# Optimization experiments

Measured on AMD Instinct MI355X. Metric: run time of the kernel, lower is better.

The kernel has to match this reference:

```python
"""Hybrid streaming-encoder trunk: DEPTH post-norm (DeepNorm) layers, each with
(1) a parallel-branch token mixer (stick-breaking attention branch + S5 diagonal
state-space branch, Griffin-style per-channel sigmoid-gated merge, one output
projection) and (2) a dense SwiGLU channel mixer; every sub-layer is modulated
by a per-sequence conditioning vector through adaLN shift / scale / gate.

Inputs:  x (BATCH, SEQ, D_MODEL) float32, c (BATCH, D_MODEL) float32, plus the
         per-layer parameters stacked along a leading DEPTH axis.
Output:  (BATCH, SEQ, D_MODEL).
"""
import math
import jax, jax.numpy as jnp
from jax import lax

D_MODEL = 1024
BATCH = 4
SEQ = 8192
DEPTH = 2

CHUNK = 64
Q_BLOCK = 128
SB_HEADS = 8
SB_HEAD_DIM = 64
SB_WIDTH = SB_HEADS * SB_HEAD_DIM
SSM_WIDTH = D_MODEL // 2
SSM_GROUP = 16
SSM_GROUPS = SSM_WIDTH // SSM_GROUP
SSM_STATE = 64
DT_MIN = 1e-3
DT_MAX = 1e-1
FFN_HIDDEN = ((8 * D_MODEL // 3 + 255) // 256) * 256
IN_SPLITS = (SB_WIDTH, 2 * SB_WIDTH, 3 * SB_WIDTH, 3 * SB_WIDTH + SSM_WIDTH,
             3 * SB_WIDTH + SSM_WIDTH + D_MODEL)
IN_COLS = 3 * SB_WIDTH + SSM_WIDTH + 2 * D_MODEL
N_MOD = 6
DEEPNORM_ALPHA = (2 * DEPTH) ** 0.25
DEEPNORM_BETA = (8 * DEPTH) ** -0.25
LN_EPS = 1e-5


def _normalize(x):
    """Parameter-free LayerNorm, statistics in float32."""
    xf = x.astype(jnp.float32)
    mu = jnp.mean(xf, axis=-1, keepdims=True)
    var = jnp.mean(jnp.square(xf - mu), axis=-1, keepdims=True)
    return ((xf - mu) * lax.rsqrt(var + LN_EPS)).astype(x.dtype)


def _layer_norm(x, g, b):
    return _normalize(x) * g + b


def stick_breaking_attention(q, k, v):
    """q, k, v: (B, S, H, Dh). Strictly causal stick-breaking attention.
    beta[t,s] = sigmoid(q_t.k_s / sqrt(Dh));
    A[t,s] = beta[t,s] * prod_{s<j<t} (1 - beta[t,j]), in log space.
    Returns (B, S, H*Dh)."""
    b, s, h, dh = q.shape
    nb = s // Q_BLOCK
    f32 = jnp.float32
    qb = q.astype(f32).reshape(b, nb, Q_BLOCK, h, dh).transpose(1, 0, 3, 2, 4)
    kt = k.astype(f32).transpose(0, 2, 1, 3)
    vt = v.astype(f32).transpose(0, 2, 1, 3)
    key_pos = jnp.arange(s, dtype=jnp.int32)
    scale = 1.0 / math.sqrt(dh)

    def one_block(args):
        q_blk, blk = args
        q_pos = blk * Q_BLOCK + jnp.arange(Q_BLOCK, dtype=jnp.int32)
        z = jnp.einsum('bhqd,bhkd->bhqk', q_blk, kt) * scale
        causal = key_pos[None, :] < q_pos[:, None]
        log_beta = jax.nn.log_sigmoid(z)
        log_one_minus = jnp.where(causal, log_beta - z, 0.0)
        after = lax.cumsum(log_one_minus, axis=3, reverse=True) - log_one_minus
        w = jnp.where(causal, jnp.exp(log_beta + after), 0.0)
        return jnp.einsum('bhqk,bhkd->bhqd', w, vt)

    out = lax.map(one_block, (qb, jnp.arange(nb, dtype=jnp.int32)))
    return out.transpose(1, 0, 3, 2, 4).reshape(b, s, h * dh).astype(v.dtype)


def s5_branch(u, a_re, a_im, log_dt, b_re, b_im, c_re, c_im, d_skip, w_glu, b_glu):
    """u: (B, S, SSM_WIDTH). Grouped MIMO diagonal complex SSM (S5), ZOH,
    scanned forward in time chunk by chunk (associative scan inside a chunk,
    carried state across chunks), then y = Re(C h) + D u, GELU, GLU."""
    f32 = jnp.float32
    c64 = jnp.complex64
    bsz, s, _ = u.shape
    n_chunks = s // CHUNK
    uf = u.astype(f32)
    lam = lax.complex(a_re.astype(f32), a_im.astype(f32))
    dt = jnp.exp(log_dt.astype(f32))[:, None]
    lam_dt = lam * dt
    lam_bar = jnp.exp(lam_dt)
    b_mat = lax.complex(b_re.astype(f32), b_im.astype(f32))
    b_bar = ((lam_bar - 1.0) / lam)[..., None] * b_mat
    c_mat = lax.complex(c_re.astype(f32), c_im.astype(f32))
    steps = jnp.arange(1, CHUNK + 1, dtype=f32)
    powers = jnp.exp(lam_dt[None] * steps[:, None, None].astype(c64))
    a_seq = jnp.broadcast_to(lam_bar[None, None], (CHUNK, bsz, SSM_GROUPS, SSM_STATE))

    u_chunks = uf.reshape(bsz, n_chunks, CHUNK, SSM_GROUPS, SSM_GROUP).transpose(1, 2, 0, 3, 4)

    def combine(left, right):
        a_l, b_l = left
        a_r, b_r = right
        return a_r * a_l, a_r * b_l + b_r

    def step(state, u_c):
        bu = jnp.einsum('gpc,lbgc->lbgp', b_bar, u_c.astype(c64))
        _, h_loc = lax.associative_scan(combine, (a_seq, bu), axis=0)
        h = h_loc + powers[:, None] * state[None]
        y = jnp.einsum('gcp,lbgp->lbgc', c_mat, h).real
        return h[-1], y

    state0 = jnp.zeros((bsz, SSM_GROUPS, SSM_STATE), c64)
    _, ys = lax.scan(step, state0, u_chunks)
    y = ys.transpose(2, 0, 1, 3, 4).reshape(bsz, s, SSM_WIDTH)
    y = y + d_skip.astype(f32) * uf
    y = jax.nn.gelu(y)
    y = y * jax.nn.sigmoid(y @ w_glu.astype(f32) + b_glu.astype(f32))
    return y.astype(u.dtype)


def token_mixer(h, w_in, w_sb_up, a_re, a_im, log_dt, b_re, b_im, c_re, c_im,
                d_skip, w_glu, b_glu, w_ssm_up, w_out):
    """Parallel branches on the same modulated input h (B,S,D)."""
    bsz, s, _ = h.shape
    proj = h @ w_in
    q, k, v, u, g_sb, g_ssm = jnp.split(proj, IN_SPLITS, axis=-1)
    shp = (bsz, s, SB_HEADS, SB_HEAD_DIM)
    y_sb = stick_breaking_attention(q.reshape(shp), k.reshape(shp), v.reshape(shp)) @ w_sb_up
    y_ssm = s5_branch(u, a_re, a_im, log_dt, b_re, b_im, c_re, c_im,
                      d_skip, w_glu, b_glu) @ w_ssm_up
    merged = jax.nn.sigmoid(g_sb) * y_sb + jax.nn.sigmoid(g_ssm) * y_ssm
    return merged @ w_out


def swiglu_ffn(h, w_ffn_in, w_ffn_out):
    gate, up = jnp.split(h @ w_ffn_in, 2, axis=-1)
    return (jax.nn.silu(gate) * up) @ w_ffn_out


def setup_inputs(seed: int = 0) -> dict:
    key = jax.random.key(seed)
    ks = jax.random.split(key, 32)
    f32 = jnp.float32

    def nrm(k, shape, scale):
        return jax.random.normal(k, shape, f32) * scale

    G, P, Cg = SSM_GROUPS, SSM_STATE, SSM_GROUP
    n = jnp.arange(P, dtype=f32)
    return {
        "x": nrm(ks[0], (BATCH, SEQ, D_MODEL), 1.0),
        "c": nrm(ks[1], (BATCH, D_MODEL), 1.0),
        "w_ada": nrm(ks[2], (DEPTH, D_MODEL, N_MOD * D_MODEL), 0.5 * D_MODEL ** -0.5),
        "b_ada": nrm(ks[3], (DEPTH, N_MOD * D_MODEL), 0.02),
        "w_in": nrm(ks[4], (DEPTH, D_MODEL, IN_COLS), D_MODEL ** -0.5),
        "w_sb_up": nrm(ks[5], (DEPTH, SB_WIDTH, D_MODEL), SB_WIDTH ** -0.5),
        "ssm_a_re": -0.5 + nrm(ks[6], (DEPTH, G, P), 0.01),
        "ssm_a_im": math.pi * n + nrm(ks[7], (DEPTH, G, P), 0.01),
        "ssm_log_dt": jax.random.uniform(ks[8], (DEPTH, G), f32,
                                         math.log(DT_MIN), math.log(DT_MAX)),
        "ssm_b_re": nrm(ks[9], (DEPTH, G, P, Cg), (2 * Cg) ** -0.5),
        "ssm_b_im": nrm(ks[10], (DEPTH, G, P, Cg), (2 * Cg) ** -0.5),
        "ssm_c_re": nrm(ks[11], (DEPTH, G, Cg, P), P ** -0.5),
        "ssm_c_im": nrm(ks[12], (DEPTH, G, Cg, P), P ** -0.5),
        "ssm_d": 1.0 + nrm(ks[13], (DEPTH, SSM_WIDTH), 0.1),
        "w_glu": nrm(ks[14], (DEPTH, SSM_WIDTH, SSM_WIDTH), SSM_WIDTH ** -0.5),
        "b_glu": nrm(ks[15], (DEPTH, SSM_WIDTH), 0.02),
        "w_ssm_up": nrm(ks[16], (DEPTH, SSM_WIDTH, D_MODEL), SSM_WIDTH ** -0.5),
        "w_out": nrm(ks[17], (DEPTH, D_MODEL, D_MODEL), D_MODEL ** -0.5 * DEEPNORM_BETA),
        "ln1_g": 1.0 + nrm(ks[18], (DEPTH, D_MODEL), 0.02),
        "ln1_b": nrm(ks[19], (DEPTH, D_MODEL), 0.02),
        "w_ffn_in": nrm(ks[20], (DEPTH, D_MODEL, 2 * FFN_HIDDEN), D_MODEL ** -0.5),
        "w_ffn_out": nrm(ks[21], (DEPTH, FFN_HIDDEN, D_MODEL), FFN_HIDDEN ** -0.5 * DEEPNORM_BETA),
        "ln2_g": 1.0 + nrm(ks[22], (DEPTH, D_MODEL), 0.02),
        "ln2_b": nrm(ks[23], (DEPTH, D_MODEL), 0.02),
    }


def reference(x, c, w_ada, b_ada, w_in, w_sb_up, ssm_a_re, ssm_a_im, ssm_log_dt,
              ssm_b_re, ssm_b_im, ssm_c_re, ssm_c_im, ssm_d, w_glu, b_glu,
              w_ssm_up, w_out, ln1_g, ln1_b, w_ffn_in, w_ffn_out, ln2_g, ln2_b):
    c_act = jax.nn.silu(c)
    for l in range(DEPTH):
        mod = c_act @ w_ada[l] + b_ada[l]
        sh_m, sc_m, g_m, sh_f, sc_f, g_f = [m[:, None, :] for m in jnp.split(mod, N_MOD, axis=-1)]
        h = _normalize(x) * (1.0 + sc_m) + sh_m
        y = token_mixer(h, w_in[l], w_sb_up[l], ssm_a_re[l], ssm_a_im[l], ssm_log_dt[l],
                        ssm_b_re[l], ssm_b_im[l], ssm_c_re[l], ssm_c_im[l], ssm_d[l],
                        w_glu[l], b_glu[l], w_ssm_up[l], w_out[l])
        x = _layer_norm(DEEPNORM_ALPHA * x + (1.0 + g_m) * y, ln1_g[l], ln1_b[l])
        h = _normalize(x) * (1.0 + sc_f) + sh_f
        y = swiglu_ffn(h, w_ffn_in[l], w_ffn_out[l])
        x = _layer_norm(DEEPNORM_ALPHA * x + (1.0 + g_f) * y, ln2_g[l], ln2_b[l])
    return x
```

## Files before the change

### kernel.hip

```cpp
#include <hip/hip_runtime.h>
#include <hip/hip_cooperative_groups.h>
#include <cstdio>
#include <cstdint>
namespace cg = cooperative_groups;

#define LAS __attribute__((address_space(3)))
typedef _Float16 f16;
typedef _Float16 f16x8 __attribute__((ext_vector_type(8)));
typedef _Float16 f16x4 __attribute__((ext_vector_type(4)));
typedef float f32x4 __attribute__((ext_vector_type(4)));
typedef float f32x16 __attribute__((ext_vector_type(16)));

constexpr int D = 1024, NB = 4, SEQ = 8192, M = NB * SEQ, NMOD = 6 * D;
constexpr int INC = 4096, FH = 2816;
constexpr float ALPHA = 1.41421356237309515f;
constexpr float LN_EPS = 1e-5f;
constexpr size_t MiB = 1u << 20;
constexpr size_t WS_WL = 29 * MiB;
constexpr size_t W_IN = 0, W_SBUP = 8 * MiB, W_GLU = 9 * MiB, W_SSMUP = 9 * MiB + MiB / 2, W_OUT = 10 * MiB + MiB / 2, W_FIN = 12 * MiB + MiB / 2, W_FOUT = 23 * MiB + MiB / 2;
constexpr size_t WS_SSM = 58 * MiB, WS_SSML = 10 * MiB + MiB / 2;
constexpr size_t S_TW = 0, S_W1 = 6 * MiB, S_KD = 10 * MiB;
constexpr size_t WS_MOD = 79 * MiB;
constexpr size_t MOD_BYTES = 2 * 4 * 6144 * 4;
constexpr size_t WS_XN = 80 * MiB;
constexpr size_t WS_Q = 144 * MiB, WS_K = 176 * MiB, WS_VT = 208 * MiB, WS_UG = 240 * MiB, WS_SG = 288 * MiB, WS_O = 416 * MiB, WS_S = 448 * MiB, WS_YS = 480 * MiB;
constexpr size_t WS_S5 = WS_Q, WS_TMP = WS_K, WS_MRG = WS_O;
constexpr size_t WS_H = 144 * MiB, WS_R2 = 320 * MiB;
constexpr size_t WS_NEED = 512 * MiB;
constexpr int LDS_BYTES = 147456;

namespace pg8 {
constexpr int BM = 256, BK = 64, HALF = 128, HTB = HALF * BK * 2, NXCD = 8, WGM = 8;
__host__ __device__ __forceinline__ int lds_byte(int r, int c) { const int st = (r >> 4) * 2 + (c >> 5), rr = r & 15, cc = c & 31, ob = rr * 64 + cc * 2; return st * 1024 + (ob ^ (((ob >> 9) & 1) << 5)); }
__host__ __device__ __forceinline__ void stage_rc(int b, int& R, int& C) { const int st = b / 1024, sb = b % 1024, swz = sb ^ (((sb >> 9) & 1) << 5); R = (st >> 1) * 16 + swz / 64; C = (st & 1) * 32 + (swz % 64) / 2; }

struct Unit { int pm, pn; };
struct Gemm { const f16* A; const f16* Bt; int K, lda, ldb; };

struct StaticOrder {
    int nM, nN, nwg, G, c;
    __device__ void init(int M_, int N_, int G_, int c_) { nM = M_ / BM; nN = N_ / BM; nwg = nM * nN; G = G_; c = c_; }
    __device__ bool next(int i, Unit& u) const {
        const long L = (long)i * G + c; if (L >= nwg) return false;
        int wgid = (int)L; { const int q = nwg / NXCD, r = nwg % NXCD, xcd = wgid % NXCD, off = wgid / NXCD; wgid = (xcd < r ? xcd * (q + 1) : r * (q + 1) + (xcd - r) * q) + off; }
        const int nig = WGM * nN, gid = wgid / nig, fm = gid * WGM, gsz = (nM - fm) < WGM ? (nM - fm) : WGM;
        u.pm = fm + ((wgid % nig) % gsz); u.pn = (wgid % nig) / gsz; return true;
    }
};
struct GroupOrder {
    int G, c;
    __device__ bool next(int i, Unit& u) const { const int L = i * G + c; if (L >= 256) return false; u.pm = L; u.pn = L >> 3; return true; }
};

template <class Epi, class Sched, bool ALIGN_EPI>
__device__ __forceinline__ void gemm_phase(LAS unsigned char* lds, const Gemm g, const Sched& S, const Epi& E, int wid_in) {
    int tid = (wid_in << 6) | (int)__builtin_amdgcn_mbcnt_hi(~0u, __builtin_amdgcn_mbcnt_lo(~0u, 0u)); asm volatile("" : "+v"(tid));
    const int wid = __builtin_amdgcn_readfirstlane(tid >> 6), lane = tid & 63, wr = wid >> 2, wc = wid & 3, fr = lane & 15, fq = lane >> 4;
    const int K = g.K, nt = K / BK;
    unsigned voffA[2], voffB[2];
#pragma unroll
    for (int i = 0; i < 2; ++i) { int R, C; stage_rc(tid * 16 + i * 8192, R, C);
        voffA[i] = (unsigned)(R * g.lda + C) * 2u; voffB[i] = (unsigned)(R * g.ldb + C) * 2u; }
    const size_t kstep = (size_t)(BK * 2);
    const size_t hstepA = (size_t)HALF * g.lda * 2, hstepB = (size_t)HALF * g.ldb * 2;
    const size_t tstepA = 2 * hstepA, tstepB = 2 * hstepB;
    const unsigned ldsw = (unsigned)wid * 1024u;
    const int aoff = lds_byte(wr * 64 + fr, fq * 8), boff = lds_byte(wc * 32 + fr, fq * 8);
#define PG8_SA(b, h) (((b) * 2 + (h)) * HTB)
#define PG8_SB(b, h) ((4 + (b) * 2 + (h)) * HTB)
#define PG8_STAGE(bufoff, gbase, voff) do { _Pragma("unroll") for (int _i = 0; _i < 2; ++_i) \
        __builtin_amdgcn_global_load_lds((const unsigned*)((const char*)(gbase) + (voff)[_i]), (LAS unsigned*)(lds + (bufoff) + ldsw + _i * 8192), 16, 0, 0); } while (0)
#define PG8_LDA(dst, b, h) do { _Pragma("unroll") for (int m = 0; m < 4; ++m) _Pragma("unroll") for (int k = 0; k < 2; ++k) dst[m][k] = *(const LAS f16x8*)(lds + PG8_SA(b, h) + aoff + m * 2048 + k * 1024); } while (0)
#define PG8_LDB(dst, b, h) do { _Pragma("unroll") for (int n = 0; n < 2; ++n) _Pragma("unroll") for (int k = 0; k < 2; ++k) dst[n][k] = *(const LAS f16x8*)(lds + PG8_SB(b, h) + boff + n * 2048 + k * 1024); } while (0)
#define PG8_MMA(ai, bj, At, Bt) do { __builtin_amdgcn_s_setprio(1); _Pragma("unroll") for (int m = 0; m < 4; ++m) _Pragma("unroll") for (int n = 0; n < 2; ++n) _Pragma("unroll") for (int k = 0; k < 2; ++k) \
        acc[ai][bj][m][n] = __builtin_amdgcn_mfma_f32_16x16x32_f16(Bt[n][k], At[m][k], acc[ai][bj][m][n], 0, 0, 0); __builtin_amdgcn_s_setprio(0); } while (0)
#define PG8_WAIT_V(n) asm volatile("s_waitcnt vmcnt(" #n ")" ::: "memory")
#define PG8_WAIT_L(n) asm volatile("s_waitcnt lgkmcnt(" #n ")" ::: "memory")
#define PG8_BAR __builtin_amdgcn_s_barrier()
#define PG8_SCHED __builtin_amdgcn_sched_barrier(0)
    Unit cur, nxt; int ui = 0;
    if (!S.next(0, cur)) return;
    f32x4 acc[2][2][4][2];
#pragma unroll
    for (int a = 0; a < 2; ++a)
#pragma unroll
        for (int b = 0; b < 2; ++b)
#pragma unroll
            for (int m = 0; m < 4; ++m)
#pragma unroll
                for (int n = 0; n < 2; ++n) acc[a][b][m][n] = (f32x4){0.f, 0.f, 0.f, 0.f};
    f16x8 At[4][2], B0[2][2], B1[2][2];
    const char* cA = (const char*)g.A + (size_t)cur.pm * tstepA; const char* cB = (const char*)g.Bt + (size_t)cur.pn * tstepB;
    PG8_STAGE(PG8_SB(0, 0), cB, voffB); PG8_STAGE(PG8_SB(0, 1), cB + hstepB, voffB); PG8_STAGE(PG8_SA(0, 0), cA, voffA); PG8_STAGE(PG8_SA(0, 1), cA + hstepA, voffA);
    if (wr == 1) PG8_BAR;
    PG8_WAIT_V(2); PG8_BAR;
    PG8_STAGE(PG8_SB(1, 0), cB + kstep, voffB); PG8_STAGE(PG8_SA(1, 0), cA + kstep, voffA); PG8_STAGE(PG8_SB(1, 1), cB + hstepB + kstep, voffB);
    PG8_WAIT_V(6); PG8_BAR;
    for (;;) {
        const bool has_next = S.next(ui + 1, nxt);
        const char* nA = has_next ? (const char*)g.A + (size_t)nxt.pm * tstepA : cA; const char* nB = has_next ? (const char*)g.Bt + (size_t)nxt.pn * tstepB : cB;
        for (int t = 0; t < nt; t += 2) {
            const bool last = (t == nt - 2);
            const char* a1 = cA + (size_t)(t + 1) * kstep;
            const char* a2 = last ? nA : cA + (size_t)(t + 2) * kstep; const char* b2 = last ? nB : cB + (size_t)(t + 2) * kstep;
            const char* a3 = a2 + kstep; const char* b3 = b2 + kstep;
            PG8_LDB(B0, 0, 0); PG8_LDB(B1, 0, 1); PG8_SCHED; PG8_LDA(At, 0, 0); PG8_STAGE(PG8_SA(1, 1), a1 + hstepA, voffA);
            PG8_WAIT_V(8); PG8_WAIT_L(0); PG8_BAR; PG8_MMA(0, 0, At, B0); PG8_MMA(0, 1, At, B1); PG8_BAR; PG8_SCHED;
            PG8_LDA(At, 0, 1); PG8_STAGE(PG8_SB(0, 0), b2, voffB); PG8_STAGE(PG8_SB(0, 1), b2 + hstepB, voffB); PG8_STAGE(PG8_SA(0, 0), a2, voffA);
            PG8_WAIT_V(8); PG8_WAIT_L(0); PG8_BAR; PG8_MMA(1, 0, At, B0); PG8_MMA(1, 1, At, B1); PG8_BAR; PG8_SCHED;
            PG8_LDB(B0, 1, 0); PG8_LDB(B1, 1, 1); PG8_SCHED; PG8_LDA(At, 1, 0); PG8_STAGE(PG8_SA(0, 1), a2 + hstepA, voffA);
            PG8_WAIT_V(8); PG8_WAIT_L(0); PG8_BAR; PG8_MMA(0, 0, At, B0); PG8_MMA(0, 1, At, B1); PG8_BAR; PG8_SCHED;
            PG8_LDA(At, 1, 1); PG8_STAGE(PG8_SB(1, 0), b3, voffB); PG8_STAGE(PG8_SB(1, 1), b3 + hstepB, voffB); PG8_STAGE(PG8_SA(1, 0), a3, voffA);
// ... 257 lines not shown
                const float a3 = off, a2 = a3 + z1[r + 3], a1 = a2 + z1[r + 2], a0 = a1 + z1[r + 1];
                e1[r] = __expf(e1[r] + a0); e1[r + 1] = __expf(e1[r + 1] + a1); e1[r + 2] = __expf(e1[r + 2] + a2); e1[r + 3] = __expf(e1[r + 3] + a3);
            }
        }
        carry += tot;
#pragma unroll
        for (int j = 0; j < 4; ++j) {
            f16x8 wb;
#pragma unroll
            for (int i = 0; i < 8; ++i) wb[i] = (f16)((j < 2) ? e0[8 * (j & 1) + i] : e1[8 * (j & 1) + i]);
            const f16* vp = vbase + k0 + 16 * j;
            const f16x4 va0 = *(const f16x4*)(vp), va1 = *(const f16x4*)(vp + 8);
            const f16x4 vb0 = *(const f16x4*)(vp + (size_t)32 * SEQ), vb1 = *(const f16x4*)(vp + (size_t)32 * SEQ + 8);
            f16x8 fa, fb;
#pragma unroll
            for (int i = 0; i < 4; ++i) { fa[i] = va0[i]; fa[4 + i] = va1[i]; fb[i] = vb0[i]; fb[4 + i] = vb1[i]; }
            o0 = __builtin_amdgcn_mfma_f32_32x32x16_f16(fa, wb, o0, 0, 0, 0);
            o1 = __builtin_amdgcn_mfma_f32_32x32x16_f16(fb, wb, o1, 0, 0, 0);
        }
        if (__all(carry < -104.0f)) break;
    }
    f16* op = O + (rowbase + tq) * 512 + h * 64 + 4 * hi;
#pragma unroll
    for (int g = 0; g < 4; ++g) {
        f32x4 a, c;
#pragma unroll
        for (int j = 0; j < 4; ++j) { a[j] = o0[4 * g + j]; c[j] = o1[4 * g + j]; }
        *(f16x4*)(op + 8 * g) = cvt4(a); *(f16x4*)(op + 32 + 8 * g) = cvt4(c);
    }
}

__device__ __forceinline__ void row_stats(const f32x4 (&v)[4], float& mean, float& rstd) {
    float s = 0.f;
#pragma unroll
    for (int j = 0; j < 4; ++j) s += (v[j][0] + v[j][1]) + (v[j][2] + v[j][3]);
    mean = wave_sum(s) * (1.f / D);
    float q = 0.f;
#pragma unroll
    for (int j = 0; j < 4; ++j) { const f32x4 d = v[j] - mean; q += (d[0] * d[0] + d[1] * d[1]) + (d[2] * d[2] + d[3] * d[3]); }
    rstd = 1.0f / sqrtf(wave_sum(q) * (1.f / D) + LN_EPS);
}
__device__ __forceinline__ void row_mod(const float* xrow, const float* sh, const float* sc, f16* orow, int lane) {
    f32x4 v[4];
#pragma unroll
    for (int j = 0; j < 4; ++j) v[j] = *(const f32x4*)(xrow + 4 * lane + 256 * j);
    float mean, rstd; row_stats(v, mean, rstd);
#pragma unroll
    for (int j = 0; j < 4; ++j) { const int c = 4 * lane + 256 * j; const f32x4 s1 = *(const f32x4*)(sc + c) + 1.0f, s0 = *(const f32x4*)(sh + c);
        *(f16x4*)(orow + c) = cvt4((v[j] - mean) * rstd * s1 + s0); }
}
__device__ __forceinline__ void row_ln2(const float* rrow, const float* lg, const float* lb, float* xout, bool wh, const float* sh, const float* sc, f16* orow, int lane) {
    f32x4 v[4];
#pragma unroll
    for (int j = 0; j < 4; ++j) v[j] = *(const f32x4*)(rrow + 4 * lane + 256 * j);
    float mean, rstd; row_stats(v, mean, rstd);
#pragma unroll
    for (int j = 0; j < 4; ++j) { const int c = 4 * lane + 256 * j; v[j] = (v[j] - mean) * rstd * *(const f32x4*)(lg + c) + *(const f32x4*)(lb + c);
        *(f32x4*)(xout + c) = v[j]; }
    if (wh) {
        row_stats(v, mean, rstd);
#pragma unroll
        for (int j = 0; j < 4; ++j) { const int c = 4 * lane + 256 * j; const f32x4 s1 = *(const f32x4*)(sc + c) + 1.0f, s0 = *(const f32x4*)(sh + c);
            *(f16x4*)(orow + c) = cvt4((v[j] - mean) * rstd * s1 + s0); }
    }
}

__device__ __forceinline__ void transpose_item(const float* W, int K, int N, f16* WT, int mode, LAS float* scr, int item, int lane) {
    const int nblk = N / 32, kb = item / nblk, nb = item % nblk, k0 = 64 * kb, n0 = 32 * nb;
#pragma unroll 8
    for (int i = 0; i < 32; ++i) { const int kk = 2 * i + (lane >> 5); scr[kk * 33 + (lane & 31)] = W[(size_t)(k0 + kk) * N + n0 + (lane & 31)]; }
    asm volatile("s_waitcnt lgkmcnt(0)" ::: "memory");
    const int c = lane & 7;
#pragma unroll
    for (int j = 0; j < 4; ++j) { const int n = (lane >> 3) + 8 * j; const LAS float* s = scr + (8 * c) * 33 + n;
        f16x8 o;
#pragma unroll
        for (int e = 0; e < 8; ++e) o[e] = (f16)s[e * 33];
        const int nn = n0 + n; int drow = nn;
        if (mode == 1) { const int hh = nn < FH ? nn : nn - FH; drow = (hh >> 7) * 256 + (nn < FH ? 0 : 128) + (hh & 127); }
        *(f16x8*)(WT + (size_t)drow * K + k0 + 8 * c) = o; }
    asm volatile("s_waitcnt lgkmcnt(0)" ::: "memory");
}

struct Args { const float* in[24]; float* out; unsigned char* ws; };
enum { I_X = 0, I_C, I_WADA, I_BADA, I_WIN, I_WSBUP, I_ARE, I_AIM, I_LOGDT, I_BRE, I_BIM, I_CRE, I_CIM, I_DSKIP, I_WGLU, I_BGLU, I_WSSMUP, I_WOUT, I_LN1G, I_LN1B, I_WFIN, I_WFOUT, I_LN2G, I_LN2B };

template <class T> __device__ __forceinline__ T* opq(T* p) { asm volatile("" : "+s"(p)); return p; }
#define PHASE_BEGIN unsigned char* ws = opq(a.ws); float* DOUT = opq(a.out); int wv_ = wave_s; asm volatile("" : "+s"(wv_)); int tid = (wv_ << 6) | (int)__builtin_amdgcn_mbcnt_hi(~0u, __builtin_amdgcn_mbcnt_lo(~0u, 0u)); asm volatile("" : "+v"(tid)); \
    const int lane = tid & 63, wave = __builtin_amdgcn_readfirstlane(tid >> 6), gw = bid * 8 + wave, gtid = bid * 512 + tid; (void)lane; (void)wave; (void)gw; (void)gtid; (void)DOUT; (void)ws;

__global__ void __launch_bounds__(512, 2) mk_fwd(Args a) {
    extern __shared__ __attribute__((aligned(16))) unsigned char lds_raw[];
    LAS unsigned char* lds = (LAS unsigned char*)lds_raw;
    cg::grid_group grid = cg::this_grid();
    const int G = gridDim.x, bid = blockIdx.x, NGW = G * 8, NT = G * 512;
    const int wave_s = __builtin_amdgcn_readfirstlane((int)threadIdx.x >> 6);

    {
        PHASE_BEGIN
        float* mod = (float*)(ws + WS_MOD);
        LAS float* scr = (LAS float*)(lds + wave * 16384);
        constexpr int I0 = 16 * 128, I1 = 8 * 32, I2 = 8 * 16, I3 = 8 * 32, I4 = 16 * 32, I5 = 16 * 176, I6 = 44 * 32, IL = I0 + I1 + I2 + I3 + I4 + I5 + I6;
        for (int it = gw; it < 2 * IL; it += NGW) {
            const int l = it / IL; int r = it % IL; unsigned char* wl = ws + (size_t)l * WS_WL;
            if (r < I0) { transpose_item(a.in[I_WIN] + (size_t)l * D * INC, D, INC, (f16*)(wl + W_IN), 0, scr, r, lane); continue; } r -= I0;
            if (r < I1) { transpose_item(a.in[I_WSBUP] + (size_t)l * 512 * D, 512, D, (f16*)(wl + W_SBUP), 0, scr, r, lane); continue; } r -= I1;
            if (r < I2) { transpose_item(a.in[I_WGLU] + (size_t)l * 512 * 512, 512, 512, (f16*)(wl + W_GLU), 0, scr, r, lane); continue; } r -= I2;
            if (r < I3) { transpose_item(a.in[I_WSSMUP] + (size_t)l * 512 * D, 512, D, (f16*)(wl + W_SSMUP), 0, scr, r, lane); continue; } r -= I3;
            if (r < I4) { transpose_item(a.in[I_WOUT] + (size_t)l * D * D, D, D, (f16*)(wl + W_OUT), 0, scr, r, lane); continue; } r -= I4;
            if (r < I5) { transpose_item(a.in[I_WFIN] + (size_t)l * D * 2 * FH, D, 2 * FH, (f16*)(wl + W_FIN), 1, scr, r, lane); continue; } r -= I5;
            transpose_item(a.in[I_WFOUT] + (size_t)l * FH * D, FH, D, (f16*)(wl + W_FOUT), 0, scr, r, lane);
        }
        for (int it = gw; it < 1536; it += NGW) {
            const int l = it / 768, r = it % 768, jb = r >> 3, kc = r & 7, j = jb * 64 + lane;
            const float* w = a.in[I_WADA] + (size_t)l * D * NMOD + (size_t)(kc * 128) * NMOD + j;
            const float* cc = a.in[I_C] + kc * 128;
            float a0 = 0.f, a1 = 0.f, a2 = 0.f, a3 = 0.f;
            for (int k = 0; k < 128; ++k) {
                const float wv = w[(size_t)k * NMOD];
                const float c0 = cc[k], c1 = cc[D + k], c2 = cc[2 * D + k], c3 = cc[3 * D + k];
                a0 += c0 * sigmoidf_(c0) * wv; a1 += c1 * sigmoidf_(c1) * wv; a2 += c2 * sigmoidf_(c2) * wv; a3 += c3 * sigmoidf_(c3) * wv;
            }
            if (kc == 0) { const float bv = a.in[I_BADA][l * NMOD + j]; a0 += bv; a1 += bv; a2 += bv; a3 += bv; }
            atomicAdd(mod + (size_t)(l * 4 + 0) * NMOD + j, a0); atomicAdd(mod + (size_t)(l * 4 + 1) * NMOD + j, a1);
            atomicAdd(mod + (size_t)(l * 4 + 2) * NMOD + j, a2); atomicAdd(mod + (size_t)(l * 4 + 3) * NMOD + j, a3);
        }
        for (int e = gtid; e < 2 * 32 * 65536; e += NT) {
            const int col = e & 255, row = (e >> 8) & 255, lg = e >> 16;
            float val = 0.f;
            if (row < 128) {
                const int p = row & 63, isim = row >> 6, j = col >> 4, ci = col & 15;
                const float are = a.in[I_ARE][lg * 64 + p], aim = a.in[I_AIM][lg * 64 + p], dt = expf(a.in[I_LOGDT][lg]);
                float lr, li; cexp_k(are * dt, aim * dt, 1.0f, lr, li);
                const float nr = lr - 1.0f, ni = li, den = 1.0f / (are * are + aim * aim);
                const float cr = (nr * are + ni * aim) * den, ci_ = (ni * are - nr * aim) * den;
                float pr, pi; cexp_k(are * dt, aim * dt, (float)(15 - j), pr, pi);
                const float qr = pr * cr - pi * ci_, qi = pr * ci_ + pi * cr;
                const float br = a.in[I_BRE][(size_t)(lg * 64 + p) * 16 + ci], bi = a.in[I_BIM][(size_t)(lg * 64 + p) * 16 + ci];
                val = isim ? (qr * bi + qi * br) : (qr * br - qi * bi);
            }
            const int l = lg >> 5, g = lg & 31;
            ((f16*)(ws + WS_SSM + (size_t)l * WS_SSML + S_W1))[((size_t)(g * 256 + row)) * 256 + col] = (f16)val;
        }
        for (int e = gtid; e < 2 * 32 * 32768; e += NT) {
            const int c2 = e & 127, row = (e >> 7) & 255, lg = e >> 15;
            const int p = c2 & 63, isim = c2 >> 6, i = row >> 4, co = row & 15;
            const float are = a.in[I_ARE][lg * 64 + p], aim = a.in[I_AIM][lg * 64 + p], dt = expf(a.in[I_LOGDT][lg]);
            float pr, pi; cexp_k(are * dt, aim * dt, (float)(i + 1), pr, pi);
            const float cr = a.in[I_CRE][(size_t)(lg * 16 + co) * 64 + p], ci_ = a.in[I_CIM][(size_t)(lg * 16 + co) * 64 + p];
            const float val = isim ? -(cr * pi + ci_ * pr) : (cr * pr - ci_ * pi);
            const int l = lg >> 5, g = lg & 31;
            ((f16*)(ws + WS_SSM + (size_t)l * WS_SSML + S_TW))[((size_t)(g * 256 + row)) * 384 + 256 + c2] = (f16)val;
        }
        for (int e = gtid; e < 2 * 32 * 16 * 16; e += NT) {
            const int co = e & 15, d = (e >> 4) & 15, lg = e >> 8;
            const float dt = expf(a.in[I_LOGDT][lg]);
            float accv[16];
#pragma unroll
            for (int ci = 0; ci < 16; ++ci) accv[ci] = 0.f;
            for (int p = 0; p < 64; ++p) {
                const float are = a.in[I_ARE][lg * 64 + p], aim = a.in[I_AIM][lg * 64 + p];
                float lr, li; cexp_k(are * dt, aim * dt, 1.0f, lr, li);
                const float nr = lr - 1.0f, ni = li, den = 1.0f / (are * are + aim * aim);
                const float cr = (nr * are + ni * aim) * den, ci_ = (ni * are - nr * aim) * den;
                float pr, pi; cexp_k(are * dt, aim * dt, (float)d, pr, pi);
                const float qr = pr * cr - pi * ci_, qi = pr * ci_ + pi * cr;
                const float c_r = a.in[I_CRE][(size_t)(lg * 16 + co) * 64 + p], c_i = a.in[I_CIM][(size_t)(lg * 16 + co) * 64 + p];
                const float er = c_r * qr - c_i * qi, ei = c_r * qi + c_i * qr;
                const float* brp = a.in[I_BRE] + (size_t)(lg * 64 + p) * 16; const float* bip = a.in[I_BIM] + (size_t)(lg * 64 + p) * 16;
#pragma unroll
                for (int ci = 0; ci < 16; ++ci) accv[ci] += er * brp[ci] - ei * bip[ci];
            }
            const int l = lg >> 5, g = lg & 31;
            float* kd = (float*)(ws + WS_SSM + (size_t)l * WS_SSML + S_KD) + ((size_t)((g * 16 + d) * 16 + co)) * 16;
#pragma unroll
            for (int ci = 0; ci < 16; ++ci) kd[ci] = accv[ci];
        }
    }
    grid.sync();
    {
        PHASE_BEGIN
        const float* mod = (const float*)(ws + WS_MOD); f16* XN = (f16*)(ws + WS_XN);
        for (int m = gw; m < M; m += NGW) { const int b = m >> 13; const float* mb = mod + (size_t)b * NMOD;
            row_mod(a.in[I_X] + (size_t)m * D, mb, mb + D, XN + (size_t)m * D, lane); }
        for (int e = gtid; e < 2 * 32 * 65536; e += NT) {
            const int col = e & 255, row = (e >> 8) & 255, lg = e >> 16, l = lg >> 5, g = lg & 31;
            const int i = row >> 4, co = row & 15, j = col >> 4, ci = col & 15;
            float val = 0.f;
            if (j <= i) val = ((const float*)(ws + WS_SSM + (size_t)l * WS_SSML + S_KD))[((size_t)((g * 16 + (i - j)) * 16 + co)) * 16 + ci];
            ((f16*)(ws + WS_SSM + (size_t)l * WS_SSML + S_TW))[((size_t)(g * 256 + row)) * 384 + col] = (f16)val;
        }
    }
    grid.sync();

#pragma unroll 1
    for (int l = 0; l < 2; ++l) {
        { PHASE_BEGIN
          pg8::Gemm g{(const f16*)(ws + WS_XN), (const f16*)(ws + (size_t)l * WS_WL + W_IN), D, D, D}; pg8::StaticOrder S; S.init(M, INC, G, bid);
          EpiInProj E{(f16*)(ws + WS_Q), (f16*)(ws + WS_K), (f16*)(ws + WS_VT), (f16*)(ws + WS_UG), (f16*)(ws + WS_SG)};
          pg8::gemm_phase<EpiInProj, pg8::StaticOrder, true>(lds, g, S, E, wave); }
        grid.sync();
        { PHASE_BEGIN
          for (int u = gw; u < 8192; u += NGW) attn_unit((const f16*)(ws + WS_Q), (const f16*)(ws + WS_K), (const f16*)(ws + WS_VT), (f16*)(ws + WS_O), u >> 8, u & 255, lane); }
        __syncthreads();
        { PHASE_BEGIN
          pg8::Gemm g{(const f16*)(ws + WS_UG), (const f16*)(ws + WS_SSM + (size_t)l * WS_SSML + S_W1), 256, 384, 256}; pg8::GroupOrder S{G, bid};
          EpiSsm1 E{(float*)(ws + WS_S)};
          pg8::gemm_phase<EpiSsm1, pg8::GroupOrder, false>(lds, g, S, E, wave); }
        grid.sync();
        { PHASE_BEGIN
          if (wave == 0 && bid < 128) {
            const float* Sb = (const float*)(ws + WS_S); f16* Ug = (f16*)(ws + WS_UG);
            const int b = bid >> 5, g = bid & 31, lg = l * 32 + g, p = lane;
            const float are = a.in[I_ARE][lg * 64 + p], aim = a.in[I_AIM][lg * 64 + p], dt = expf(a.in[I_LOGDT][lg]);
            float ar, ai; cexp_k(are * dt, aim * dt, 16.0f, ar, ai);
            float sr = 0.f, si = 0.f;
            const size_t row0 = (size_t)g * 2048 + (size_t)b * 512;
            for (int c0 = 0; c0 < 512; c0 += 8) {
                float vr[8], vi[8];
#pragma unroll
                for (int q = 0; q < 8; ++q) { const float* sp = Sb + (row0 + c0 + q) * 128 + p; vr[q] = sp[0]; vi[q] = sp[64]; }
#pragma unroll
                for (int q = 0; q < 8; ++q) {
                    f16* up = Ug + (row0 + c0 + q) * 384 + 256 + p; up[0] = (f16)sr; up[64] = (f16)si;
                    const float nr = ar * sr - ai * si + vr[q], ni = ar * si + ai * sr + vi[q]; sr = nr; si = ni;
                }
            }
          } }
        grid.sync();
        { PHASE_BEGIN
          pg8::Gemm g{(const f16*)(ws + WS_UG), (const f16*)(ws + WS_SSM + (size_t)l * WS_SSML + S_TW), 384, 384, 384}; pg8::GroupOrder S{G, bid};
          EpiSsm3 E{(const f16*)(ws + WS_UG), a.in[I_DSKIP] + l * 512, (f16*)(ws + WS_YS)};
          pg8::gemm_phase<EpiSsm3, pg8::GroupOrder, false>(lds, g, S, E, wave); }
        grid.sync();
        { PHASE_BEGIN
          pg8::Gemm g{(const f16*)(ws + WS_YS), (const f16*)(ws + (size_t)l * WS_WL + W_GLU), 512, 512, 512}; pg8::StaticOrder S; S.init(M, 512, G, bid);
          EpiGlu E{(const f16*)(ws + WS_YS), a.in[I_BGLU] + l * 512, (f16*)(ws + WS_S5)};
          pg8::gemm_phase<EpiGlu, pg8::StaticOrder, true>(lds, g, S, E, wave); }
        { PHASE_BEGIN
          pg8::Gemm g{(const f16*)(ws + WS_O), (const f16*)(ws + (size_t)l * WS_WL + W_SBUP), 512, 512, 512}; pg8::StaticOrder S; S.init(M, D, G, bid);
          EpiUp<false> E{(const f16*)(ws + WS_SG), 0, nullptr, (f16*)(ws + WS_TMP)};
          pg8::gemm_phase<EpiUp<false>, pg8::StaticOrder, true>(lds, g, S, E, wave); }
        grid.sync();
        { PHASE_BEGIN
          pg8::Gemm g{(const f16*)(ws + WS_S5), (const f16*)(ws + (size_t)l * WS_WL + W_SSMUP), 512, 512, 512}; pg8::StaticOrder S; S.init(M, D, G, bid);
          EpiUp<true> E{(const f16*)(ws + WS_SG), 1024, (const f16*)(ws + WS_TMP), (f16*)(ws + WS_MRG)};
          pg8::gemm_phase<EpiUp<true>, pg8::StaticOrder, true>(lds, g, S, E, wave); }
        grid.sync();
        { PHASE_BEGIN
          pg8::Gemm g{(const f16*)(ws + WS_MRG), (const f16*)(ws + (size_t)l * WS_WL + W_OUT), D, D, D}; pg8::StaticOrder S; S.init(M, D, G, bid);
          EpiRes E{l == 0 ? a.in[I_X] : (const float*)DOUT, (const float*)(ws + WS_MOD) + (size_t)l * 4 * NMOD + 2 * D, DOUT};
          pg8::gemm_phase<EpiRes, pg8::StaticOrder, true>(lds, g, S, E, wave); }
        grid.sync();
        { PHASE_BEGIN
          const float* modl = (const float*)(ws + WS_MOD) + (size_t)l * 4 * NMOD; f16* XN = (f16*)(ws + WS_XN);
          for (int m = gw; m < M; m += NGW) { const int b = m >> 13; const float* mb = modl + (size_t)b * NMOD;
            row_ln2(DOUT + (size_t)m * D, a.in[I_LN1G] + l * D, a.in[I_LN1B] + l * D, DOUT + (size_t)m * D, true, mb + 3 * D, mb + 4 * D, XN + (size_t)m * D, lane); } }
        grid.sync();
        { PHASE_BEGIN
          pg8::Gemm g{(const f16*)(ws + WS_XN), (const f16*)(ws + (size_t)l * WS_WL + W_FIN), D, D, D}; pg8::StaticOrder S; S.init(M, 2 * FH, G, bid);
          EpiFfnIn E{(f16*)(ws + WS_H)};
          pg8::gemm_phase<EpiFfnIn, pg8::StaticOrder, true>(lds, g, S, E, wave); }
        grid.sync();
        { PHASE_BEGIN
          pg8::Gemm g{(const f16*)(ws + WS_H), (const f16*)(ws + (size_t)l * WS_WL + W_FOUT), FH, FH, FH}; pg8::StaticOrder S; S.init(M, D, G, bid);
          EpiRes E{DOUT, (const float*)(ws + WS_MOD) + (size_t)l * 4 * NMOD + 5 * D, (float*)(ws + WS_R2)};
          pg8::gemm_phase<EpiRes, pg8::StaticOrder, true>(lds, g, S, E, wave); }
        grid.sync();
        { PHASE_BEGIN
          const float* modn = (const float*)(ws + WS_MOD) + (size_t)4 * NMOD; f16* XN = (f16*)(ws + WS_XN); const float* R2 = (const float*)(ws + WS_R2);
          for (int m = gw; m < M; m += NGW) { const int b = m >> 13; const float* mb = modn + (size_t)b * NMOD;
            row_ln2(R2 + (size_t)m * D, a.in[I_LN2G] + l * D, a.in[I_LN2B] + l * D, DOUT + (size_t)m * D, l == 0, mb, mb + D, XN + (size_t)m * D, lane); } }
        if (l == 0) grid.sync();
    }
}

extern "C" void kernel_launch(void* const* d_in, const int* in_sizes, int n_in, void* d_out, int out_size, void* d_ws, size_t ws_size, hipStream_t stream) {
    static int grid = 0;
    if (grid == 0) {
        if (n_in != 24 || in_sizes[0] != M * D || out_size != M * D || ws_size < WS_NEED) { fprintf(stderr, "kernel_launch: unexpected shapes (n_in %d, in0 %d, out %d, ws %zu)\n", n_in, n_in > 0 ? in_sizes[0] : -1, out_size, ws_size); grid = -1; return; }
        int dev = 0, cus = 0, per_cu = 0;
        if (hipGetDevice(&dev) != hipSuccess || hipDeviceGetAttribute(&cus, hipDeviceAttributeMultiprocessorCount, dev) != hipSuccess) { grid = -1; return; }
        if (hipFuncSetAttribute((const void*)mk_fwd, hipFuncAttributeMaxDynamicSharedMemorySize, LDS_BYTES) != hipSuccess) { fprintf(stderr, "kernel_launch: hipFuncSetAttribute failed\n"); grid = -1; return; }
        if (hipOccupancyMaxActiveBlocksPerMultiprocessor(&per_cu, (const void*)mk_fwd, 512, LDS_BYTES) != hipSuccess || per_cu < 1) { fprintf(stderr, "kernel_launch: occupancy query says %d blocks per CU\n", per_cu); per_cu = 1; }
        (void)hipGetLastError();
        grid = cus * 1;
    }
    if (grid < 0) return;
    (void)hipMemsetAsync((char*)d_ws + WS_MOD, 0, MOD_BYTES, stream);
    Args a{};
    for (int i = 0; i < 24; ++i) a.in[i] = (const float*)d_in[i];
    a.out = (float*)d_out; a.ws = (unsigned char*)d_ws;
    void* args[] = {&a};
    hipError_t e = hipLaunchCooperativeKernel((const void*)mk_fwd, dim3(grid), dim3(512), args, LDS_BYTES, stream);
    if (e != hipSuccess) fprintf(stderr, "cooperative launch failed: %s (grid %d)\n", hipGetErrorString(e), grid);
}
```

Baseline: 3.882 ms.

## Replace cooperative grid.sync with hierarchical per-XCD atomic barrier

Most grid-wide cooperative-groups syncs between phases are replaced by a custom two-level barrier: blocks first arrive on a per-XCD counter, then one arriver per XCD meets at a top-level counter before releasing its XCD through a generation word. The goal is to cut the latency and cross-die atomic traffic of the generic grid barrier across the many phase boundaries. It adds a wider workspace memset, spin-with-timeout logic, and REP_* repeat macros that are set to 1. Correctness depends on the hand-written fences and on the block counts per XCD being registered before the first barrier.

```diff
diff --git a/kernel.hip b/kernel.hip
--- a/kernel.hip
+++ b/kernel.hip
@@ -22,12 +22,19 @@
 constexpr size_t S_TW = 0, S_W1 = 6 * MiB, S_KD = 10 * MiB;
 constexpr size_t WS_MOD = 79 * MiB;
 constexpr size_t MOD_BYTES = 2 * 4 * 6144 * 4;
+constexpr size_t WS_BAR = WS_MOD + 256 * 1024, ZERO_BYTES = 256 * 1024 + 16 * 1024;
 constexpr size_t WS_XN = 80 * MiB;
 constexpr size_t WS_Q = 144 * MiB, WS_K = 176 * MiB, WS_VT = 208 * MiB, WS_UG = 240 * MiB, WS_SG = 288 * MiB, WS_O = 416 * MiB, WS_S = 448 * MiB, WS_YS = 480 * MiB;
 constexpr size_t WS_S5 = WS_Q, WS_TMP = WS_K, WS_MRG = WS_O;
 constexpr size_t WS_H = 144 * MiB, WS_R2 = 320 * MiB;
 constexpr size_t WS_NEED = 512 * MiB;
 constexpr int LDS_BYTES = 147456;
+#define REP_ATTN 1
+#define REP_SCAN 1
+#define REP_TABLES 1
+#define REP_ROW 1
+#define REP_SYNC 1
+#define GSYNC() do { XcdBarrier xb_; xb_.bar = (unsigned*)(opq(a.ws) + WS_BAR); { unsigned x_ = xcc_s; asm volatile("" : "+s"(x_)); xb_.x = x_; } xb_.st = (volatile LAS unsigned*)(lds + 131072); xcd_barrier(xb_, is_t0()); } while (0)
 
 namespace pg8 {
 constexpr int BM = 256, BK = 64, HALF = 128, HTB = HALF * BK * 2, NXCD = 8, WGM = 8;
@@ -451,6 +458,63 @@
     asm volatile("s_waitcnt lgkmcnt(0)" ::: "memory");
 }
 
+
+#define XB_TMO      128
+#define XB_XCNT(j)  (256  + 64 * (j))
+#define XB_XSUB(j)  (1280 + 64 * (j))
+#define XB_XGEN(j)  (2304 + 64 * (j))
+#define XB_TOP      3328
+#define XB_TOPGEN   3392
+#define XCD_BAR_WORDS 3456
+#define XB_SPIN_CAP (1u << 22)
+__device__ __forceinline__ unsigned xb_ld(unsigned* p)              { return __hip_atomic_load(p, __ATOMIC_RELAXED, __HIP_MEMORY_SCOPE_AGENT); }
+__device__ __forceinline__ unsigned xb_add(unsigned* p, unsigned v) { return __hip_atomic_fetch_add(p, v, __ATOMIC_RELAXED, __HIP_MEMORY_SCOPE_AGENT); }
+__device__ __forceinline__ unsigned xb_xcc_id() { return (unsigned)__builtin_amdgcn_s_getreg((3 << 11) | 20) & 0xFu; }
+#define XB_SPIN(cond, bar) do { unsigned _sp = 0; while (cond) { __builtin_amdgcn_s_sleep(1); \
+    if ((++_sp & 255u) == 0u) { if (xb_ld(&(bar)[XB_TMO])) break; if (_sp > XB_SPIN_CAP) { atomicAdd(&(bar)[XB_TMO], 1u); break; } } } } while (0)
+struct XcdBarrier { unsigned* bar; unsigned x; volatile LAS unsigned* st; };
+__device__ __forceinline__ void xcd_barrier_complete(unsigned* bar, unsigned x, unsigned& nloc, unsigned& nx) {
+    const unsigned G = gridDim.x * gridDim.y * gridDim.z;
+    unsigned sum, cnt, mine, sp = 0u;
+    for (;;) {
+        sum = 0u; cnt = 0u; mine = 0u;
+#pragma unroll
+        for (unsigned j = 0; j < 16; ++j) { const unsigned c = xb_ld(&bar[XB_XCNT(j)]); sum += c; cnt += (c > 0u) ? 1u : 0u; mine = (j == x) ? c : mine; }
+        if (sum == G) break;
+        __builtin_amdgcn_s_sleep(1);
+        if ((++sp & 255u) == 0u) { if (xb_ld(&bar[XB_TMO])) break; if (sp > XB_SPIN_CAP) { atomicAdd(&bar[XB_TMO], 1u); break; } }
+    }
+    nloc = mine > 0u ? mine : 1u; nx = cnt > 0u ? cnt : 1u;
+}
+__device__ __forceinline__ void xcd_barrier(const XcdBarrier& b, bool t0) {
+    asm volatile("s_waitcnt vmcnt(0)" ::: "memory");
+    __syncthreads();
+    if (t0) {
+        unsigned* bar = b.bar;
+        __builtin_amdgcn_s_waitcnt(0);
+        unsigned nloc = b.st[0], nx = b.st[1];
+        if (nloc == 0u) { xcd_barrier_complete(bar, b.x, nloc, nx); b.st[0] = nloc; b.st[1] = nx; }
+        const unsigned old = xb_add(&bar[XB_XSUB(b.x)], 1u);
+        const unsigned gen = old / nloc;
+        if (old + 1u == (gen + 1u) * nloc) {
+            __builtin_amdgcn_fence(__ATOMIC_RELEASE, "agent");
+            asm volatile("s_waitcnt vmcnt(0)" ::: "memory");
+            const unsigned og = xb_add(&bar[XB_TOP], 1u);
+            const unsigned tg = og / nx;
+            if (og + 1u == (tg + 1u) * nx) xb_add(&bar[XB_TOPGEN], 1u);
+            else XB_SPIN(xb_ld(&bar[XB_TOPGEN]) == tg, bar);
+            __builtin_amdgcn_fence(__ATOMIC_ACQUIRE, "agent");
+            xb_add(&bar[XB_XGEN(b.x)], 1u);
+            asm volatile("s_waitcnt vmcnt(0)" ::: "memory");
+        } else {
+            XB_SPIN(xb_ld(&bar[XB_XGEN(b.x)]) == gen, bar);
+            __builtin_amdgcn_fence(__ATOMIC_ACQUIRE, "agent");
+            asm volatile("s_waitcnt vmcnt(0)" ::: "memory");
+        }
+    }
+    __syncthreads();
+}
+
 struct Args { const float* in[24]; float* out; unsigned char* ws; };
 enum { I_X = 0, I_C, I_WADA, I_BADA, I_WIN, I_WSBUP, I_ARE, I_AIM, I_LOGDT, I_BRE, I_BIM, I_CRE, I_CIM, I_DSKIP, I_WGLU, I_BGLU, I_WSSMUP, I_WOUT, I_LN1G, I_LN1B, I_WFIN, I_WFOUT, I_LN2G, I_LN2B };
 
@@ -464,6 +528,11 @@
     cg::grid_group grid = cg::this_grid();
     const int G = gridDim.x, bid = blockIdx.x, NGW = G * 8, NT = G * 512;
     const int wave_s = __builtin_amdgcn_readfirstlane((int)threadIdx.x >> 6);
+    const unsigned xcc_s = xb_xcc_id();
+    if (threadIdx.x < 2) ((volatile LAS unsigned*)(lds + 131072))[threadIdx.x] = 0u;
+    if (threadIdx.x == 0) (void)xb_add((unsigned*)(a.ws + WS_BAR) + XB_XCNT(xcc_s), 1u);
+    __syncthreads();
+#define is_t0() (wave_s == 0 && __builtin_amdgcn_mbcnt_hi(~0u, __builtin_amdgcn_mbcnt_lo(~0u, 0u)) == 0u)
 
     {
         PHASE_BEGIN
@@ -494,6 +563,7 @@
             atomicAdd(mod + (size_t)(l * 4 + 0) * NMOD + j, a0); atomicAdd(mod + (size_t)(l * 4 + 1) * NMOD + j, a1);
             atomicAdd(mod + (size_t)(l * 4 + 2) * NMOD + j, a2); atomicAdd(mod + (size_t)(l * 4 + 3) * NMOD + j, a3);
         }
+        for (int rep_ = 0; rep_ < REP_TABLES; ++rep_) {
         for (int e = gtid; e < 2 * 32 * 65536; e += NT) {
             const int col = e & 255, row = (e >> 8) & 255, lg = e >> 16;
             float val = 0.f;
@@ -545,12 +615,13 @@
 #pragma unroll
             for (int ci = 0; ci < 16; ++ci) kd[ci] = accv[ci];
         }
+        }
     }
     grid.sync();
     {
         PHASE_BEGIN
         const float* mod = (const float*)(ws + WS_MOD); f16* XN = (f16*)(ws + WS_XN);
-        for (int m = gw; m < M; m += NGW) { const int b = m >> 13; const float* mb = mod + (size_t)b * NMOD;
+        for (int rep_ = 0; rep_ < REP_ROW; ++rep_) for (int m = gw; m < M; m += NGW) { const int b = m >> 13; const float* mb = mod + (size_t)b * NMOD;
             row_mod(a.in[I_X] + (size_t)m * D, mb, mb + D, XN + (size_t)m * D, lane); }
         for (int e = gtid; e < 2 * 32 * 65536; e += NT) {
             const int col = e & 255, row = (e >> 8) & 255, lg = e >> 16, l = lg >> 5, g = lg & 31;
@@ -560,7 +631,7 @@
             ((f16*)(ws + WS_SSM + (size_t)l * WS_SSML + S_TW))[((size_t)(g * 256 + row)) * 384 + col] = (f16)val;
         }
     }
-    grid.sync();
+    GSYNC();
 
 #pragma unroll 1
     for (int l = 0; l < 2; ++l) {
@@ -568,17 +639,17 @@
           pg8::Gemm g{(const f16*)(ws + WS_XN), (const f16*)(ws + (size_t)l * WS_WL + W_IN), D, D, D}; pg8::StaticOrder S; S.init(M, INC, G, bid);
           EpiInProj E{(f16*)(ws + WS_Q), (f16*)(ws + WS_K), (f16*)(ws + WS_VT), (f16*)(ws + WS_UG), (f16*)(ws + WS_SG)};
           pg8::gemm_phase<EpiInProj, pg8::StaticOrder, true>(lds, g, S, E, wave); }
-        grid.sync();
-        { PHASE_BEGIN
-          for (int u = gw; u < 8192; u += NGW) attn_unit((const f16*)(ws + WS_Q), (const f16*)(ws + WS_K), (const f16*)(ws + WS_VT), (f16*)(ws + WS_O), u >> 8, u & 255, lane); }
+        GSYNC();
+        { PHASE_BEGIN
+          for (int rep_ = 0; rep_ < REP_ATTN; ++rep_) for (int u = gw; u < 8192; u += NGW) attn_unit((const f16*)(ws + WS_Q), (const f16*)(ws + WS_K), (const f16*)(ws + WS_VT), (f16*)(ws + WS_O), u >> 8, u & 255, lane); }
         __syncthreads();
         { PHASE_BEGIN
           pg8::Gemm g{(const f16*)(ws + WS_UG), (const f16*)(ws + WS_SSM + (size_t)l * WS_SSML + S_W1), 256, 384, 256}; pg8::GroupOrder S{G, bid};
           EpiSsm1 E{(float*)(ws + WS_S)};
           pg8::gemm_phase<EpiSsm1, pg8::GroupOrder, false>(lds, g, S, E, wave); }
-        grid.sync();
-        { PHASE_BEGIN
-          if (wave == 0 && bid < 128) {
+        GSYNC();
+        { PHASE_BEGIN
+          for (int rep_ = 0; rep_ < REP_SCAN; ++rep_) if (wave == 0 && bid < 128) {
             const float* Sb = (const float*)(ws + WS_S); f16* Ug = (f16*)(ws + WS_UG);
             const int b = bid >> 5, g = bid & 31, lg = l * 32 + g, p = lane;
             const float are = a.in[I_ARE][lg * 64 + p], aim = a.in[I_AIM][lg * 64 + p], dt = expf(a.in[I_LOGDT][lg]);
@@ -596,12 +667,12 @@
                 }
             }
           } }
-        grid.sync();
+        GSYNC();
         { PHASE_BEGIN
           pg8::Gemm g{(const f16*)(ws + WS_UG), (const f16*)(ws + WS_SSM + (size_t)l * WS_SSML + S_TW), 384, 384, 384}; pg8::GroupOrder S{G, bid};
           EpiSsm3 E{(const f16*)(ws + WS_UG), a.in[I_DSKIP] + l * 512, (f16*)(ws + WS_YS)};
           pg8::gemm_phase<EpiSsm3, pg8::GroupOrder, false>(lds, g, S, E, wave); }
-        grid.sync();
+        GSYNC();
         { PHASE_BEGIN
           pg8::Gemm g{(const f16*)(ws + WS_YS), (const f16*)(ws + (size_t)l * WS_WL + W_GLU), 512, 512, 512}; pg8::StaticOrder S; S.init(M, 512, G, bid);
           EpiGlu E{(const f16*)(ws + WS_YS), a.in[I_BGLU] + l * 512, (f16*)(ws + WS_S5)};
@@ -610,37 +681,37 @@
           pg8::Gemm g{(const f16*)(ws + WS_O), (const f16*)(ws + (size_t)l * WS_WL + W_SBUP), 512, 512, 512}; pg8::StaticOrder S; S.init(M, D, G, bid);
           EpiUp<false> E{(const f16*)(ws + WS_SG), 0, nullptr, (f16*)(ws + WS_TMP)};
           pg8::gemm_phase<EpiUp<false>, pg8::StaticOrder, true>(lds, g, S, E, wave); }
-        grid.sync();
+        GSYNC();
         { PHASE_BEGIN
           pg8::Gemm g{(const f16*)(ws + WS_S5), (const f16*)(ws + (size_t)l * WS_WL + W_SSMUP), 512, 512, 512}; pg8::StaticOrder S; S.init(M, D, G, bid);
           EpiUp<true> E{(const f16*)(ws + WS_SG), 1024, (const f16*)(ws + WS_TMP), (f16*)(ws + WS_MRG)};
           pg8::gemm_phase<EpiUp<true>, pg8::StaticOrder, true>(lds, g, S, E, wave); }
-        grid.sync();
+        GSYNC();
         { PHASE_BEGIN
           pg8::Gemm g{(const f16*)(ws + WS_MRG), (const f16*)(ws + (size_t)l * WS_WL + W_OUT), D, D, D}; pg8::StaticOrder S; S.init(M, D, G, bid);
           EpiRes E{l == 0 ? a.in[I_X] : (const float*)DOUT, (const float*)(ws + WS_MOD) + (size_t)l * 4 * NMOD + 2 * D, DOUT};
           pg8::gemm_phase<EpiRes, pg8::StaticOrder, true>(lds, g, S, E, wave); }
-        grid.sync();
+        GSYNC();
         { PHASE_BEGIN
           const float* modl = (const float*)(ws + WS_MOD) + (size_t)l * 4 * NMOD; f16* XN = (f16*)(ws + WS_XN);
           for (int m = gw; m < M; m += NGW) { const int b = m >> 13; const float* mb = modl + (size_t)b * NMOD;
             row_ln2(DOUT + (size_t)m * D, a.in[I_LN1G] + l * D, a.in[I_LN1B] + l * D, DOUT + (size_t)m * D, true, mb + 3 * D, mb + 4 * D, XN + (size_t)m * D, lane); } }
-        grid.sync();
+        GSYNC();
         { PHASE_BEGIN
           pg8::Gemm g{(const f16*)(ws + WS_XN), (const f16*)(ws + (size_t)l * WS_WL + W_FIN), D, D, D}; pg8::StaticOrder S; S.init(M, 2 * FH, G, bid);
           EpiFfnIn E{(f16*)(ws + WS_H)};
           pg8::gemm_phase<EpiFfnIn, pg8::StaticOrder, true>(lds, g, S, E, wave); }
-        grid.sync();
+        GSYNC();
         { PHASE_BEGIN
           pg8::Gemm g{(const f16*)(ws + WS_H), (const f16*)(ws + (size_t)l * WS_WL + W_FOUT), FH, FH, FH}; pg8::StaticOrder S; S.init(M, D, G, bid);
           EpiRes E{DOUT, (const float*)(ws + WS_MOD) + (size_t)l * 4 * NMOD + 5 * D, (float*)(ws + WS_R2)};
           pg8::gemm_phase<EpiRes, pg8::StaticOrder, true>(lds, g, S, E, wave); }
-        grid.sync();
+        GSYNC();
         { PHASE_BEGIN
           const float* modn = (const float*)(ws + WS_MOD) + (size_t)4 * NMOD; f16* XN = (f16*)(ws + WS_XN); const float* R2 = (const float*)(ws + WS_R2);
           for (int m = gw; m < M; m += NGW) { const int b = m >> 13; const float* mb = modn + (size_t)b * NMOD;
             row_ln2(R2 + (size_t)m * D, a.in[I_LN2G] + l * D, a.in[I_LN2B] + l * D, DOUT + (size_t)m * D, l == 0, mb, mb + D, XN + (size_t)m * D, lane); } }
-        if (l == 0) grid.sync();
+        if (l == 0) GSYNC();
     }
 }
 
@@ -656,7 +727,7 @@
         grid = cus * 1;
     }
     if (grid < 0) return;
-    (void)hipMemsetAsync((char*)d_ws + WS_MOD, 0, MOD_BYTES, stream);
+    (void)hipMemsetAsync((char*)d_ws + WS_MOD, 0, ZERO_BYTES, stream);
     Args a{};
     for (int i = 0; i < 24; ++i) a.in[i] = (const float*)d_in[i];
     a.out = (float*)d_out; a.ws = (unsigned char*)d_ws;
```

Result: faster. 3.379 ms (-13.0%).
